# Optimization experiments

Hardware: AMD Instinct MI355X
Metric: run time of the kernel (lower is better)

Reference implementation:

```python
import jax
import jax.numpy as jnp
from jax import lax
import numpy as np

D_MODEL = 1024
BATCH = 8
SEQ = 8192
DEPTH = 2

GLA_HEADS = 4
GLA_DK = 64
GLA_DV = 128
GLA_GATE_RANK = 16
GLA_GATE_TEMP = 16.0
GLA_CHUNK = 64
NSA_HEADS = 8
NSA_KV_GROUPS = 2
NSA_HPG = NSA_HEADS // NSA_KV_GROUPS
NSA_DH = 64
NSA_CMP_BLOCK = 32
NSA_CMP_STRIDE = 16
NSA_CMP_HIDDEN = 128
NSA_SEL_BLOCK = 64
NSA_TOPN = 16
NSA_WINDOW = 512
NSA_QBLOCK = 128
NSA_BRANCHES = 3
SGU_WIDTH = 2 * D_MODEL
SGU_GROUPS = 8
SGU_CHUNK = 128
FFN_HIDDEN = 4 * D_MODEL
NORM_EPS = 1e-6
NEG_BIG = -1e30
POS_BIG = 1e30

EVEN_PROJ_SIZES = (GLA_HEADS * GLA_DK, GLA_HEADS * GLA_DK, GLA_HEADS * GLA_DV, GLA_GATE_RANK, GLA_HEADS * GLA_DV, NSA_HEADS * NSA_DH, NSA_KV_GROUPS * NSA_DH, NSA_KV_GROUPS * NSA_DH, NSA_KV_GROUPS * NSA_DH, NSA_KV_GROUPS * NSA_DH, NSA_KV_GROUPS * NSA_DH, NSA_KV_GROUPS * NSA_DH, NSA_HEADS * NSA_BRANCHES)
EVEN_PROJ_WIDTH = sum(EVEN_PROJ_SIZES)
EVEN_MIX_WIDTH = GLA_HEADS * GLA_DV + NSA_HEADS * NSA_DH


def _rms_norm(x, g):
    xf = x.astype(jnp.float32)
    y = xf * lax.rsqrt(jnp.mean(xf * xf, axis=-1, keepdims=True) + NORM_EPS)
    return (y * g).astype(x.dtype)


def _masked_softmax(s, mask):
    m = mask.astype(jnp.float32)
    s = jnp.where(mask, s, NEG_BIG)
    p = jnp.exp(s - jnp.max(s, axis=-1, keepdims=True)) * m
    return p / jnp.maximum(jnp.sum(p, axis=-1, keepdims=True), 1e-30)


def _squared_relu_mlp(x, w1, w2):
    h = jax.nn.relu(x @ w1)
    return (h * h) @ w2


def _gla(q, k, v, g_lr, r, w_gate, b_gate, norm_g):
    f32 = jnp.float32
    bsz, seq, _ = q.shape
    c = GLA_CHUNK
    nc = seq // c
    glog = jax.nn.log_sigmoid((g_lr @ w_gate + b_gate).astype(f32)) / GLA_GATE_TEMP

    def chunks(t, d):
        return t.astype(f32).reshape(bsz, nc, c, GLA_HEADS, d).transpose(0, 3, 1, 2, 4)

    qc = chunks(q, GLA_DK) * (GLA_DK ** -0.5)
    kc = chunks(k, GLA_DK)
    vc = chunks(v, GLA_DV)
    b = jnp.cumsum(chunks(glog, GLA_DK), axis=3)
    b_last = b[:, :, :, -1:, :]
    q_t = qc * jnp.exp(b)
    k_t = kc * jnp.exp(-b)
    k_end = kc * jnp.exp(b_last - b)
    causal = jnp.tril(jnp.ones((c, c), dtype=bool))
    a = jnp.where(causal, jnp.einsum('bhnid,bhnjd->bhnij', q_t, k_t), 0.0)
    o_intra = jnp.einsum('bhnij,bhnjv->bhniv', a, vc)
    ds = jnp.einsum('bhnjd,bhnjv->bhndv', k_end, vc)
    decay = jnp.exp(b_last[:, :, :, 0, :])

    def step(state, inp):
        dec, d = inp
        return dec[..., None] * state + d, state

    s0 = jnp.zeros((bsz, GLA_HEADS, GLA_DK, GLA_DV), f32)
    _, s_prev = lax.scan(step, s0, (jnp.moveaxis(decay, 2, 0), jnp.moveaxis(ds, 2, 0)))
    s_prev = jnp.moveaxis(s_prev, 0, 2)
    o = o_intra + jnp.einsum('bhnid,bhndv->bhniv', q_t, s_prev)
    o = o.transpose(0, 2, 3, 1, 4).reshape(bsz, seq, GLA_HEADS, GLA_DV)
    o = o * lax.rsqrt(jnp.mean(o * o, axis=-1, keepdims=True) + NORM_EPS) * norm_g
    o = o.reshape(bsz, seq, GLA_HEADS * GLA_DV) * jax.nn.silu(r.astype(f32))
    return o.astype(q.dtype)


def _nsa(q, kc, vc, ks, vs, kw, vw, gate_logits, cmp_pos, cmp_w1, cmp_w2):
    f32 = jnp.float32
    bsz, seq, _ = q.shape
    g_n, hpg, dh, qb_len, w = NSA_KV_GROUPS, NSA_HPG, NSA_DH, NSA_QBLOCK, NSA_WINDOW
    n_qb = seq // qb_len
    n_cmp = (seq - NSA_CMP_BLOCK) // NSA_CMP_STRIDE + 1
    n_sel = seq // NSA_SEL_BLOCK
    topn = min(NSA_TOPN, n_sel)
    scale = dh ** -0.5

    def kv_heads(t):
        return t.reshape(bsz, seq, g_n, dh)

    cmp_idx = jnp.arange(n_cmp)[:, None] * NSA_CMP_STRIDE + jnp.arange(NSA_CMP_BLOCK)[None, :]

    def compress(t, i):
        blocks = kv_heads(t)[:, cmp_idx] + cmp_pos[i][None, None, :, None, :]
        blocks = blocks.transpose(0, 3, 1, 2, 4).reshape(bsz, g_n, n_cmp, NSA_CMP_BLOCK * dh)
        return jax.nn.gelu(blocks @ cmp_w1[i]) @ cmp_w2[i]

    k_cmp = compress(kc, 0)
    v_cmp = compress(vc, 1)
    cmp_start = jnp.arange(n_cmp) * NSA_CMP_STRIDE
    cmp_end = cmp_start + NSA_CMP_BLOCK - 1
    sel_start = jnp.arange(n_sel) * NSA_SEL_BLOCK
    overlap = ((cmp_start[:, None] < sel_start[None, :] + NSA_SEL_BLOCK)
               & (cmp_start[:, None] + NSA_CMP_BLOCK > sel_start[None, :])).astype(f32)

    k_sel = kv_heads(ks).reshape(bsz, n_sel, NSA_SEL_BLOCK, g_n, dh).transpose(0, 3, 1, 2, 4)
    v_sel = kv_heads(vs).reshape(bsz, n_sel, NSA_SEL_BLOCK, g_n, dh).transpose(0, 3, 1, 2, 4)
    pad = ((0, 0), (0, 0), (w, 0), (0, 0))
    k_win = jnp.pad(kv_heads(kw).transpose(0, 2, 1, 3), pad)
    v_win = jnp.pad(kv_heads(vw).transpose(0, 2, 1, 3), pad)

    qb = (q * scale).reshape(bsz, n_qb, qb_len, g_n, hpg, dh).transpose(1, 0, 3, 4, 2, 5)
    gb = jax.nn.sigmoid(gate_logits.astype(f32)).reshape(bsz, n_qb, qb_len, g_n, hpg, NSA_BRANCHES)
    gb = gb.transpose(1, 0, 3, 4, 2, 5)
    b_ix = jnp.arange(bsz)[:, None, None, None]
    g_ix = jnp.arange(g_n)[None, :, None, None]
    within = jnp.arange(NSA_SEL_BLOCK)
    win_off = jnp.arange(qb_len + w)
    sel_j = jnp.arange(n_sel)

    def block(args):
        n, qn, gn = args
        t = n * qb_len + jnp.arange(qb_len)
        s_c = jnp.einsum('bghqd,bgcd->bghqc', qn, k_cmp).astype(f32)
        p_c = _masked_softmax(s_c, cmp_end[None, :] <= t[:, None])
        o_c = jnp.einsum('bghqc,bgcd->bghqd', p_c.astype(v_cmp.dtype), v_cmp)
        imp = jnp.einsum('bgqc,cj->bgqj', jnp.sum(p_c, axis=2), overlap)
        cur = t // NSA_SEL_BLOCK
        forced = (sel_j[None, :] == 0) | (sel_j[None, :] == cur[:, None]) | (sel_j[None, :] == cur[:, None] - 1)
        allowed = sel_start[None, :] <= t[:, None]
        score = jnp.where(forced, POS_BIG, jnp.where(allowed, imp, NEG_BIG))
        top_val, top_idx = lax.top_k(score, topn)
        blk_ok = top_val > 0.5 * NEG_BIG
        k_g = k_sel[b_ix, g_ix, top_idx]
        v_g = v_sel[b_ix, g_ix, top_idx]
        kpos = top_idx[..., None] * NSA_SEL_BLOCK + within
        ok = blk_ok[..., None] & (kpos <= t[None, None, :, None, None])
        s_s = jnp.einsum('bghqd,bgqnkd->bghqnk', qn, k_g).astype(f32)
        s_s = s_s.reshape(bsz, g_n, hpg, qb_len, topn * NSA_SEL_BLOCK)
        p_s = _masked_softmax(s_s, ok.reshape(bsz, g_n, 1, qb_len, topn * NSA_SEL_BLOCK))
        p_s = p_s.reshape(bsz, g_n, hpg, qb_len, topn, NSA_SEL_BLOCK).astype(v_g.dtype)
        o_s = jnp.einsum('bghqnk,bgqnkd->bghqd', p_s, v_g)
        k_w = lax.dynamic_slice_in_dim(k_win, n * qb_len, qb_len + w, axis=2)
        v_w = lax.dynamic_slice_in_dim(v_win, n * qb_len, qb_len + w, axis=2)
        kpos_w = n * qb_len - w + win_off
        ok_w = (kpos_w[None, :] >= 0) & (kpos_w[None, :] <= t[:, None]) & (kpos_w[None, :] > t[:, None] - w)
        s_w = jnp.einsum('bghqd,bgkd->bghqk', qn, k_w).astype(f32)
        p_w = _masked_softmax(s_w, ok_w)
        o_w = jnp.einsum('bghqk,bgkd->bghqd', p_w.astype(v_w.dtype), v_w)
        out = gn[..., 0:1] * o_c + gn[..., 1:2] * o_s + gn[..., 2:3] * o_w
        return out.astype(q.dtype)

    o = lax.map(block, (jnp.arange(n_qb), qb, gb))
    return o.transpose(1, 0, 4, 2, 3, 5).reshape(bsz, seq, NSA_HEADS * dh)


def _even_mixer(x, w_in, w_out, gla_w_gate, gla_b_gate, gla_norm, nsa_gate_b, nsa_cmp_pos, nsa_cmp_w1, nsa_cmp_w2):
    offsets = [int(o) for o in np.cumsum(EVEN_PROJ_SIZES)[:-1]]
    gq, gk, gv, glr, gr, nq, kc, vc, ks, vs, kw, vw, ng = jnp.split(x @ w_in, offsets, axis=-1)
    o_a = _gla(gq, gk, gv, glr, gr, gla_w_gate, gla_b_gate, gla_norm)
    o_b = _nsa(nq, kc, vc, ks, vs, kw, vw, ng + nsa_gate_b, nsa_cmp_pos, nsa_cmp_w1, nsa_cmp_w2)
    return jnp.concatenate([o_a, o_b], axis=-1) @ w_out


def _sgu_mixer(x, w_in, ln_g, ln_b, w_s, b_s, w_out):
    bsz, seq, _ = x.shape
    h = jax.nn.gelu(x @ w_in)
    u, v = jnp.split(h, 2, axis=-1)
    vf = v.astype(jnp.float32)
    mu = jnp.mean(vf, axis=-1, keepdims=True)
    var = jnp.mean((vf - mu) ** 2, axis=-1, keepdims=True)
    v = ((vf - mu) * lax.rsqrt(var + NORM_EPS) * ln_g + ln_b).astype(x.dtype)
    n_ch = seq // SGU_CHUNK
    v = v.reshape(bsz, n_ch, SGU_CHUNK, SGU_GROUPS, SGU_WIDTH // SGU_GROUPS)
    w_causal = jnp.where(jnp.tril(jnp.ones((SGU_CHUNK, SGU_CHUNK), dtype=bool)), w_s, 0.0)
    mixed = jnp.einsum('gts,bnsgc->bntgc', w_causal, v) + b_s.T[:, :, None]
    y = u * mixed.reshape(bsz, seq, SGU_WIDTH)
    return y @ w_out


def setup_inputs(seed: int = 0) -> dict:
    key = jax.random.key(seed)
    k = jax.random.split(key, 20)
    ne = (DEPTH + 1) // 2
    no = DEPTH // 2
    f32 = jnp.float32

    def normal(kk, shape):
        return jax.random.normal(kk, shape, f32)

    def dense(kk, shape, fan_in):
        return normal(kk, shape) * (fan_in ** -0.5)

    return {
        'x': normal(k[0], (BATCH, SEQ, D_MODEL)),
        'norm_g': 1.0 + 0.05 * normal(k[1], (DEPTH, 4, D_MODEL)),
        'ffn_w1': dense(k[2], (DEPTH, D_MODEL, FFN_HIDDEN), D_MODEL),
        'ffn_w2': dense(k[3], (DEPTH, FFN_HIDDEN, D_MODEL), FFN_HIDDEN),
        'e_w_in': dense(k[4], (ne, D_MODEL, EVEN_PROJ_WIDTH), D_MODEL),
        'e_w_out': dense(k[5], (ne, EVEN_MIX_WIDTH, D_MODEL), EVEN_MIX_WIDTH),
        'gla_w_gate': dense(k[6], (ne, GLA_GATE_RANK, GLA_HEADS * GLA_DK), GLA_GATE_RANK),
        'gla_b_gate': 0.1 * normal(k[7], (ne, GLA_HEADS * GLA_DK)),
        'gla_norm': 1.0 + 0.05 * normal(k[8], (ne, GLA_HEADS, GLA_DV)),
        'nsa_gate_b': 0.1 * normal(k[9], (ne, NSA_HEADS * NSA_BRANCHES)),
        'nsa_cmp_pos': 0.1 * normal(k[10], (ne, 2, NSA_CMP_BLOCK, NSA_DH)),
        'nsa_cmp_w1': dense(k[11], (ne, 2, NSA_CMP_BLOCK * NSA_DH, NSA_CMP_HIDDEN), NSA_CMP_BLOCK * NSA_DH),
        'nsa_cmp_w2': dense(k[12], (ne, 2, NSA_CMP_HIDDEN, NSA_DH), NSA_CMP_HIDDEN),
        'o_w_in': dense(k[13], (no, D_MODEL, 2 * SGU_WIDTH), D_MODEL),
        'o_ln_g': 1.0 + 0.05 * normal(k[14], (no, SGU_WIDTH)),
        'o_ln_b': 0.02 * normal(k[15], (no, SGU_WIDTH)),
        'o_w_s': dense(k[16], (no, SGU_GROUPS, SGU_CHUNK, SGU_CHUNK), SGU_CHUNK),
# ... rest of the reference not shown
```

## Files before the change

kernel.hip:

```cpp
#include <hip/hip_runtime.h>
#include <hip/hip_cooperative_groups.h>
#include <cstdio>
namespace cg = cooperative_groups;

#ifndef MEGA
#define MEGA 1
#endif
#ifndef PROBE
#define PROBE 0
#endif

typedef unsigned short bf16_t;
typedef short bf16x8 __attribute__((ext_vector_type(8)));
typedef short s16x4 __attribute__((ext_vector_type(4)));
typedef float f32x16 __attribute__((ext_vector_type(16)));
typedef float f32v2 __attribute__((ext_vector_type(2)));
typedef __bf16 bf16v2 __attribute__((ext_vector_type(2)));
typedef unsigned u32x4 __attribute__((ext_vector_type(4)));
typedef unsigned u32x2 __attribute__((ext_vector_type(2)));
#define DI __device__ __forceinline__
DI int tid_opaque() { int t = threadIdx.x; asm volatile("" : "+v"(t)); return t; }
#define TIDX tid_opaque()

constexpr int T_TOK = 65536, SEQ = 8192, DM = 1024;
constexpr int PW = 3072;
constexpr int C_GQ = 0, C_GK = 256, C_GV = 512, C_GLR = 1024, C_GR = 1040, C_NQ = 1552, C_KC = 2064, C_VC = 2192,
              C_KS = 2320, C_VS = 2448, C_KW = 2576, C_VW = 2704, C_NG = 2832;
constexpr float EPS = 1e-6f;
constexpr int NTHR = 512, WPB = 8, LDS_BYTES = 131072 + 64;
constexpr size_t MiB = 1024ull * 1024ull;
constexpr size_t W_FFN1_0 = 0, W_FFN1_1 = 8 * MiB, W_FFN2_0 = 16 * MiB, W_FFN2_1 = 24 * MiB, W_EIN = 32 * MiB, W_EOUT = 38 * MiB,
                 W_OIN = 40 * MiB, W_OOUT = 48 * MiB, W_CW1 = 52 * MiB, W_CW2 = 53 * MiB, W_BIAS1 = 53 * MiB + 65536,
                 W_CNT = 53 * MiB + 131072;
constexpr size_t R1 = 64 * MiB, R2 = 576 * MiB, R3 = 704 * MiB, R4 = 832 * MiB, R5 = 960 * MiB;
constexpr size_t R_KCMP = R5, R_VCMPT = R5 + 1 * MiB, R_VST = R5 + 2 * MiB, R_VWT = R5 + 18 * MiB, R_DECAY = R5 + 34 * MiB;

struct Params {
  const float* x; const float* norm_g; const float* ffn_w1; const float* ffn_w2; const float* e_w_in; const float* e_w_out;
  const float* gla_w_gate; const float* gla_b_gate; const float* gla_norm; const float* nsa_gate_b; const float* cmp_pos;
  const float* cmp_w1; const float* cmp_w2; const float* o_w_in; const float* o_ln_g; const float* o_ln_b; const float* o_w_s;
  const float* o_b_s; const float* o_w_out;
  float* out; char* ws;
};

DI int crow(int r, int kb) { return (r & 3) + 8 * (r >> 2) + 4 * kb; }
DI f32x16 mfma(bf16x8 a, bf16x8 b, f32x16 c) { return __builtin_amdgcn_mfma_f32_32x32x16_bf16(a, b, c, 0, 0, 0); }
DI unsigned pk2(float a, float b) { f32v2 v = {a, b}; bf16v2 r = __builtin_convertvector(v, bf16v2); return __builtin_bit_cast(unsigned, r); }
DI bf16_t f2bf(float a) { return (bf16_t)(pk2(a, 0.f) & 0xffffu); }
DI float bf2f(bf16_t u) { return __uint_as_float(((unsigned)u) << 16); }
DI float bflo(unsigned u) { return __uint_as_float(u << 16); }
DI float bfhi(unsigned u) { return __uint_as_float(u & 0xffff0000u); }
DI bf16x8 pack8(float a0, float a1, float a2, float a3, float a4, float a5, float a6, float a7) {
  u32x4 p; p[0] = pk2(a0, a1); p[1] = pk2(a2, a3); p[2] = pk2(a4, a5); p[3] = pk2(a6, a7);
  return __builtin_bit_cast(bf16x8, p);
}
DI bf16x8 ld2x4(const bf16_t* p) {
  s16x4 lo = *(const s16x4*)p; s16x4 hi = *(const s16x4*)(p + 8);
  return __builtin_shufflevector(lo, hi, 0, 1, 2, 3, 4, 5, 6, 7);
}
DI float wave_sum(float v) {
#pragma unroll
  for (int o = 32; o > 0; o >>= 1) v += __shfl_xor(v, o);
  return v;
}
DI f32x16 zero16() { f32x16 z;
#pragma unroll
  for (int i = 0; i < 16; ++i) z[i] = 0.f; return z; }
DI float gelu_tanh(float x) { float u = 1.5957691216f * (x + 0.044715f * x * x * x); return x / (1.f + __expf(-u)); }
DI float sigmoidf_(float x) { return 1.f / (1.f + __expf(-x)); }

DI void conv_weight(const float* __restrict__ src, bf16_t* __restrict__ dst, int K, int N, int Npad) {
  const long total = (long)Npad * (K >> 3);
  const long stride = (long)gridDim.x * blockDim.x;
  for (long i = (long)blockIdx.x * blockDim.x + TIDX; i < total; i += stride) {
    const int n = (int)(i % Npad); const int k8 = (int)(i / Npad);
    float v[8];
#pragma unroll
    for (int j = 0; j < 8; ++j) v[j] = (n < N) ? src[(size_t)(k8 * 8 + j) * N + n] : 0.f;
    u32x4 o; o[0] = pk2(v[0], v[1]); o[1] = pk2(v[2], v[3]); o[2] = pk2(v[4], v[5]); o[3] = pk2(v[6], v[7]);
    *(u32x4*)(dst + (size_t)n * K + k8 * 8) = o;
  }
}
// ... 51 lines not shown
      hv[k * 4 + 0] += mv[k * 4 + 0] * rs * gg.x; hv[k * 4 + 1] += mv[k * 4 + 1] * rs * gg.y;
      hv[k * 4 + 2] += mv[k * 4 + 2] * rs * gg.z; hv[k * 4 + 3] += mv[k * 4 + 3] * rs * gg.w;
      if (HOUT_F32) {
        float4 o; o.x = hv[k * 4 + 0]; o.y = hv[k * 4 + 1]; o.z = hv[k * 4 + 2]; o.w = hv[k * 4 + 3];
        ((float4*)(hout_f + (size_t)row * DM))[k * 64 + lane] = o;
      } else {
        u32x2 o; o[0] = pk2(hv[k * 4 + 0], hv[k * 4 + 1]); o[1] = pk2(hv[k * 4 + 2], hv[k * 4 + 3]);
        *(u32x2*)(hout_b + (size_t)row * DM + k * 256 + lane * 4) = o;
      }
    }
    if (xn) {
#pragma unroll
      for (int i = 0; i < 16; ++i) s2 += hv[i] * hv[i];
      s2 = wave_sum(s2);
      const float r2 = rsqrtf(s2 * (1.f / DM) + EPS);
#pragma unroll
      for (int k = 0; k < 4; ++k) {
        const float4 gg = ((const float4*)gnext)[k * 64 + lane];
        u32x2 o; o[0] = pk2(hv[k * 4 + 0] * r2 * gg.x, hv[k * 4 + 1] * r2 * gg.y); o[1] = pk2(hv[k * 4 + 2] * r2 * gg.z, hv[k * 4 + 3] * r2 * gg.w);
        *(u32x2*)(xn + (size_t)row * DM + k * 256 + lane * 4) = o;
      }
    }
  }
}

DI void phase_prep(const Params& P) {
  char* ws = P.ws;
  conv_weight(P.ffn_w1, (bf16_t*)(ws + W_FFN1_0), 1024, 4096, 4096);
  conv_weight(P.ffn_w1 + (size_t)1024 * 4096, (bf16_t*)(ws + W_FFN1_1), 1024, 4096, 4096);
  conv_weight(P.ffn_w2, (bf16_t*)(ws + W_FFN2_0), 4096, 1024, 1024);
  conv_weight(P.ffn_w2 + (size_t)1024 * 4096, (bf16_t*)(ws + W_FFN2_1), 4096, 1024, 1024);
  conv_weight(P.e_w_in, (bf16_t*)(ws + W_EIN), 1024, 2856, PW);
  conv_weight(P.e_w_out, (bf16_t*)(ws + W_EOUT), 1024, 1024, 1024);
  conv_weight(P.o_w_in, (bf16_t*)(ws + W_OIN), 1024, 4096, 4096);
  conv_weight(P.o_w_out, (bf16_t*)(ws + W_OOUT), 2048, 1024, 1024);
  conv_weight(P.cmp_w1, (bf16_t*)(ws + W_CW1), 2048, 128, 128);
  conv_weight(P.cmp_w1 + 2048 * 128, (bf16_t*)(ws + W_CW1) + 128 * 2048, 2048, 128, 128);
  conv_weight(P.cmp_w2, (bf16_t*)(ws + W_CW2), 128, 64, 64);
  conv_weight(P.cmp_w2 + 128 * 64, (bf16_t*)(ws + W_CW2) + 64 * 128, 128, 64, 64);
  const int lane = TIDX & 63, wave = TIDX >> 6;
  const int gw = blockIdx.x * WPB + wave;
  if (gw < 256) {
    const int i = gw >> 7, hid = gw & 127;
    float s = 0.f;
    for (int kk = lane; kk < 2048; kk += 64) s += P.cmp_pos[i * 2048 + kk] * P.cmp_w1[((size_t)i * 2048 + kk) * 128 + hid];
    s = wave_sum(s);
    if (lane == 0) ((float*)(ws + W_BIAS1))[gw] = s;
  }
  const int gt = blockIdx.x * blockDim.x + TIDX;
  if (gt < 16) ((unsigned*)(ws + W_CNT))[gt] = 0u;
  if (gt < 16 * 64) {
    const int bg = gt >> 6, d = gt & 63;
    ((bf16_t*)(ws + R_KCMP))[((size_t)bg * 512 + 511) * 64 + d] = 0;
    ((bf16_t*)(ws + R_VCMPT))[((size_t)bg * 64 + d) * 512 + 511] = 0;
  }
  prenorm_rows(P.x, P.norm_g, (bf16_t*)(ws + R2));
}

namespace pg8 {
#define PG8_LAS __attribute__((address_space(3)))
typedef float f32x4 __attribute__((ext_vector_type(4)));
constexpr int BM = 256, BK = 64, HALF = 128, HTB = HALF * BK * 2, STAGE_BYTES = 8 * HTB, NXCD = 8, WGM = 8;
DI int lds_byte(int r, int c) { const int st = (r >> 4) * 2 + (c >> 5), rr = r & 15, cc = c & 31, ob = rr * 64 + cc * 2; return st * 1024 + (ob ^ (((ob >> 9) & 1) << 5)); }
DI void stage_rc(int b, int& R, int& C) { const int st = b / 1024, sb = b % 1024, swz = sb ^ (((sb >> 9) & 1) << 5); R = (st >> 1) * 16 + swz / 64; C = (st & 1) * 32 + (swz % 64) / 2; }
DI int perm32(int rho) { const int n = rho >> 4, i = rho & 15; return 8 * (i >> 2) + 4 * n + (i & 3); }
struct Unit { int pm, pn; };
struct Gemm { const bf16_t* A; const bf16_t* Bt; int M, N, K; };
struct StaticOrder {
  int nM, nN, nwg, G, c;
  DI void init(int M, int N, int G_, int c_) { nM = M / BM; nN = N / BM; nwg = nM * nN; G = G_; c = c_; }
  DI bool next(int i, Unit& u) const {
    const long L = (long)i * G + c; if (L >= nwg) return false;
    int wgid = (int)L; { const int q = nwg / NXCD, r = nwg % NXCD, xcd = wgid % NXCD, off = wgid / NXCD; wgid = (xcd < r ? xcd * (q + 1) : r * (q + 1) + (xcd - r) * q) + off; }
    const int nig = WGM * nN, gid = wgid / nig, fm = gid * WGM, gsz = (nM - fm) < WGM ? (nM - fm) : WGM;
    u.pm = fm + ((wgid % nig) % gsz); u.pn = (wgid % nig) / gsz; return true;
  }
};
template <int ACT> struct EpiB {
  static constexpr bool PERM = true;
  bf16_t* O; int ldc;
  DI void operator()(const f32x4 (&acc)[2][2][4][2], const Unit& u, int wr, int wc, int fr, int fq) const {
    const int row0 = u.pm * BM + wr * 64 + fr; const int col0 = u.pn * BM + wc * 32 + 8 * fq;
#pragma unroll
    for (int ai = 0; ai < 2; ++ai)
#pragma unroll
      for (int m = 0; m < 4; ++m) {
        bf16_t* rowp = O + (size_t)(row0 + ai * HALF + m * 16) * ldc + col0;
#pragma unroll
        for (int bj = 0; bj < 2; ++bj) {
          f32x4 v0 = acc[ai][bj][m][0], v1 = acc[ai][bj][m][1];
          if (ACT == 1) {
#pragma unroll
            for (int j = 0; j < 4; ++j) { const float a = fmaxf(v0[j], 0.f), b = fmaxf(v1[j], 0.f); v0[j] = a * a; v1[j] = b * b; }
          }
          if (ACT == 2) {
#pragma unroll
            for (int j = 0; j < 4; ++j) { v0[j] = gelu_tanh(v0[j]); v1[j] = gelu_tanh(v1[j]); }
          }
          u32x4 w; w[0] = pk2(v0[0], v0[1]); w[1] = pk2(v0[2], v0[3]); w[2] = pk2(v1[0], v1[1]); w[3] = pk2(v1[2], v1[3]);
          *(u32x4*)(rowp + bj * HALF) = w;
        }
      }
  }
};

template <class Epi, class Sched>
DI void gemm_phase(PG8_LAS unsigned char* lds, const Gemm g, const Sched& S, const Epi& E) {
// ... 308 lines not shown
      float ov[4];
#pragma unroll
      for (int e = 0; e < 4; ++e) {
        const float a = it ? o1[gq * 4 + e] : o0[gq * 4 + e];
        ov[e] = a * rr * gv[e] * (rv[e] / (1.f + __expf(-rv[e])));
      }
      u32x2 o; o[0] = pk2(ov[0], ov[1]); o[1] = pk2(ov[2], ov[3]);
      *(u32x2*)(mix + t * DM + h * 128 + dv) = o;
    }
  }
  __syncthreads();
}

DI void nsa_compress_task(const Params& P, int task) {
  const bf16_t* proj = (const bf16_t*)(P.ws + R1);
  const int lane = TIDX & 63, l32 = lane & 31, kb = lane >> 5;
  const int ct = task & 15, g = (task >> 4) & 1, b = (task >> 5) & 7, br = task >> 8;
  const bf16_t* w1T = (const bf16_t*)(P.ws + W_CW1) + (size_t)br * 128 * 2048;
  const bf16_t* w2T = (const bf16_t*)(P.ws + W_CW2) + (size_t)br * 64 * 128;
  const float* bias1 = (const float*)(P.ws + W_BIAS1) + br * 128;
  const int c = ct * 32 + l32;
  const int cc = c < 511 ? c : 510;
  const bf16_t* src = proj + ((size_t)b * SEQ + cc * 16) * PW + (br ? C_VC : C_KC) + g * 64 + kb * 8;
  f32x16 acc[4];
#pragma unroll
  for (int i = 0; i < 4; ++i) acc[i] = zero16();
#pragma unroll 1
  for (int ks = 0; ks < 128; ++ks) {
    const int l = ks >> 2, dh0 = (ks & 3) * 16;
    const bf16x8 bf = *(const bf16x8*)(src + (size_t)l * PW + dh0);
#pragma unroll
    for (int ht = 0; ht < 4; ++ht) {
      const bf16x8 af = *(const bf16x8*)(w1T + (size_t)(ht * 32 + l32) * 2048 + ks * 16 + kb * 8);
      acc[ht] = mfma(af, bf, acc[ht]);
    }
  }
#pragma unroll
  for (int ht = 0; ht < 4; ++ht)
#pragma unroll
    for (int r = 0; r < 16; ++r) acc[ht][r] = gelu_tanh(acc[ht][r] + bias1[ht * 32 + crow(r, kb)]);
  f32x16 o[2]; o[0] = zero16(); o[1] = zero16();
#pragma unroll
  for (int ht = 0; ht < 4; ++ht)
#pragma unroll
    for (int s = 0; s < 2; ++s) {
      const bf16x8 hf = pack8(acc[ht][8 * s], acc[ht][8 * s + 1], acc[ht][8 * s + 2], acc[ht][8 * s + 3], acc[ht][8 * s + 4], acc[ht][8 * s + 5], acc[ht][8 * s + 6], acc[ht][8 * s + 7]);
#pragma unroll
      for (int dt = 0; dt < 2; ++dt) {
        const bf16x8 wf = ld2x4(w2T + (size_t)(dt * 32 + l32) * 128 + ht * 32 + 16 * s + 4 * kb);
        o[dt] = mfma(wf, hf, o[dt]);
      }
    }
  if (c < 511) {
    if (br == 0) {
      bf16_t* dst = (bf16_t*)(P.ws + R_KCMP) + ((size_t)(b * 2 + g) * 512 + c) * 64;
#pragma unroll
      for (int dt = 0; dt < 2; ++dt)
#pragma unroll
        for (int gq = 0; gq < 4; ++gq) {
          u32x2 u; u[0] = pk2(o[dt][gq * 4], o[dt][gq * 4 + 1]); u[1] = pk2(o[dt][gq * 4 + 2], o[dt][gq * 4 + 3]);
          *(u32x2*)(dst + dt * 32 + 8 * gq + 4 * kb) = u;
        }
    } else {
      bf16_t* dst = (bf16_t*)(P.ws + R_VCMPT) + (size_t)(b * 2 + g) * 64 * 512 + c;
#pragma unroll
      for (int dt = 0; dt < 2; ++dt)
#pragma unroll
        for (int r = 0; r < 16; ++r) dst[(size_t)(dt * 32 + crow(r, kb)) * 512] = f2bf(o[dt][r]);
    }
  }
}

DI void nsa_transpose_v(const Params& P) {
  const bf16_t* proj = (const bf16_t*)(P.ws + R1);
  const int total = 2 * 8 * 2 * 1024 * 64;
  for (int u = blockIdx.x * blockDim.x + TIDX; u < total; u += gridDim.x * blockDim.x) {
    const int dh = u & 63; int rest = u >> 6; const int t8 = rest & 1023; rest >>= 10;
    const int g = rest & 1, b = (rest >> 1) & 7, which = rest >> 4;
    const bf16_t* src = proj + ((size_t)b * SEQ + t8 * 8) * PW + (which ? C_VW : C_VS) + g * 64 + dh;
    bf16_t v[8];
#pragma unroll
    for (int j = 0; j < 8; ++j) v[j] = src[(size_t)j * PW];
    u32x4 o;
#pragma unroll
    for (int j = 0; j < 4; ++j) o[j] = (unsigned)v[2 * j] | ((unsigned)v[2 * j + 1] << 16);
    bf16_t* dst = (bf16_t*)(P.ws + (which ? R_VWT : R_VST)) + ((size_t)(b * 2 + g) * 64 + dh) * SEQ + t8 * 8;
    *(u32x4*)dst = o;
  }
}

DI f32x16 qk_tile(const bf16_t* krow, const bf16x8 (&qf)[4]) {
  f32x16 s = zero16();
#pragma unroll
  for (int i = 0; i < 4; ++i) { const bf16x8 kf = *(const bf16x8*)(krow + i * 16); s = mfma(kf, qf[i], s); }
  return s;
}

DI float half_max(float x) {
  const auto r = __builtin_amdgcn_permlane32_swap(__float_as_uint(x), __float_as_uint(x), false, false);
  return fmaxf(__uint_as_float(r[0]), __uint_as_float(r[1]));
}
DI float half_sum(float x) {
  const auto r = __builtin_amdgcn_permlane32_swap(__float_as_uint(x), __float_as_uint(x), false, false);
  return __uint_as_float(r[0]) + __uint_as_float(r[1]);
}
DI s16x4 lds_tr(const char* p) { return __builtin_amdgcn_ds_read_tr16_b64_v4i16((__attribute__((address_space(3))) s16x4*)p); }

template <bool EDGE>
DI void softmax_tile(f32x16& s, int k0, int tq, int lo, bool bit, int kb, f32x16& o0, f32x16& o1, float& m, float& l) {
  constexpr float CS = 0.125f * 1.4426950408889634f;
  float tmax = -1e30f;
  if (EDGE) {
#pragma unroll
    for (int r = 0; r < 16; ++r) {
      const int key = k0 + crow(r, kb);
      const bool vd = (key <= tq) && (key > lo);
      s[r] = vd ? s[r] * CS : -1e30f;
      tmax = fmaxf(tmax, s[r]);
    }
  } else {
#pragma unroll
// ... 62 lines not shown
  const int soff = (srow * 72 + schunk) * 2;
  u32x4 rk = *(const u32x4*)(kg + (size_t)st0 * 64 * PW), rv = *(const u32x4*)(vg + (size_t)st0 * 64 * PW);
  *(u32x4*)(smem + soff) = rk; *(u32x4*)(smem + 9216 + soff) = rv;
  __syncthreads();
  for (int st = st0; st <= st1; ++st) {
    const int cur = (st - st0) & 1;
    if (st < st1) { rk = *(const u32x4*)(kg + (size_t)(st + 1) * 64 * PW); rv = *(const u32x4*)(vg + (size_t)(st + 1) * 64 * PW); }
    const bf16_t* bK = (const bf16_t*)(smem + cur * 18432);
    const char* bV = smem + cur * 18432 + 9216;
    bool bit = true;
    if (!WIN) { const unsigned mw = st < 32 ? mk0 : (st < 64 ? mk1 : (st < 96 ? mk2 : mk3)); bit = (mw >> (st & 31)) & 1u; }
    const bool any = WIN ? true : (__ballot(bit) != 0ull);
#pragma unroll
    for (int tt = 0; tt < 2; ++tt) {
      const int kt = 2 * st + tt;
      const bool in_range = WIN ? (kt <= qt && kt >= qt - 16) : (kt <= qt);
      if (in_range && any) {
        const bool edge = WIN ? (kt == qt || kt == qt - 16) : (kt == qt);
        if (edge) attn_step2<true>(bK + tt * 32 * 72, bV + tt * 32 * 144, qa, qb, kt * 32, tq, WIN ? tq - 512 : -1, bit, lane, A, B);
        else attn_step2<false>(bK + tt * 32 * 72, bV + tt * 32 * 144, qa, qb, kt * 32, tq, WIN ? tq - 512 : -1, bit, lane, A, B);
      }
    }
    if (st < st1) { *(u32x4*)(smem + (cur ^ 1) * 18432 + soff) = rk; *(u32x4*)(smem + (cur ^ 1) * 18432 + 9216 + soff) = rv; }
    __syncthreads();
  }
}

DI void fold_partial(bf16_t* dst, float f, const f32x16& a0, const f32x16& a1, int kb) {
#pragma unroll
  for (int gq = 0; gq < 4; ++gq) {
    bf16_t* d0 = dst + 8 * gq + 4 * kb;
    bf16_t* d1 = d0 + 32;
    const u32x2 p0 = *(const u32x2*)d0, p1 = *(const u32x2*)d1;
    u32x2 u0, u1;
    u0[0] = pk2(bflo(p0[0]) + f * a0[gq * 4], bfhi(p0[0]) + f * a0[gq * 4 + 1]);
    u0[1] = pk2(bflo(p0[1]) + f * a0[gq * 4 + 2], bfhi(p0[1]) + f * a0[gq * 4 + 3]);
    u1[0] = pk2(bflo(p1[0]) + f * a1[gq * 4], bfhi(p1[0]) + f * a1[gq * 4 + 1]);
    u1[1] = pk2(bflo(p1[1]) + f * a1[gq * 4 + 2], bfhi(p1[1]) + f * a1[gq * 4 + 3]);
    *(u32x2*)d0 = u0; *(u32x2*)d1 = u1;
  }
}

DI void nsa_block(const Params& P, int b, int g, int qb, char* smem) {
  const int wv = __builtin_amdgcn_readfirstlane(TIDX >> 6);
  const int qt = qb * 8 + wv;
  float* imp = (float*)smem + wv * 4096;
  const bf16_t* proj = (const bf16_t*)(P.ws + R1);
  bf16_t* mix = (bf16_t*)(P.ws + R3);
  const int lane = TIDX & 63, l32 = lane & 31, kb = lane >> 5;
  const int t0 = qt * 32, tq = t0 + l32;
  const size_t tokq = (size_t)b * SEQ + tq;
  const bf16_t* qrow = proj + tokq * PW;
  const bf16_t* kcmp = (const bf16_t*)(P.ws + R_KCMP) + (size_t)(b * 2 + g) * 512 * 64;
  const bf16_t* vcmpT = (const bf16_t*)(P.ws + R_VCMPT) + (size_t)(b * 2 + g) * 64 * 512;
  const int nct = (qt >> 4) + 1;
  {
  for (int i = lane; i < 4096; i += 64) imp[i] = 0.f;
  for (int hh = 0; hh < 4; ++hh) {
    const int head = g * 4 + hh;
    bf16x8 qf[4];
#pragma unroll
    for (int i = 0; i < 4; ++i) qf[i] = *(const bf16x8*)(qrow + C_NQ + head * 64 + i * 16 + kb * 8);
    float m = -1e30f, l = 0.f;
    for (int ct = 0; ct < nct; ++ct) {
      f32x16 s = qk_tile(kcmp + (size_t)(ct * 32 + l32) * 64 + kb * 8, qf);
      float tmax = -1e30f;
#pragma unroll
      for (int r = 0; r < 16; ++r) {
        const int c = ct * 32 + crow(r, kb);
        const bool vd = (c * 16 + 31 <= tq);
        s[r] = vd ? s[r] * 0.125f : -1e30f;
        tmax = fmaxf(tmax, s[r]);
      }
      const float mn = fmaxf(m, tmax);
      float ps = 0.f;
#pragma unroll
      for (int r = 0; r < 16; ++r) ps += (s[r] > -5e29f) ? __expf(s[r] - mn) : 0.f;
      l = l * __expf(m - mn) + ps; m = mn;
    }
    const float mo = __shfl_xor(m, 32), lo_ = __shfl_xor(l, 32);
    const float M = fmaxf(m, mo);
    const float L = l * __expf(m - M) + lo_ * __expf(mo - M);
    const float invL = 1.f / fmaxf(L, 1e-30f);
    f32x16 o0 = zero16(), o1 = zero16();
    float carry = 0.f;
    for (int ct = 0; ct < nct; ++ct) {
      f32x16 s = qk_tile(kcmp + (size_t)(ct * 32 + l32) * 64 + kb * 8, qf);
#pragma unroll
      for (int r = 0; r < 16; ++r) {
        const int c = ct * 32 + crow(r, kb);
        const bool vd = (c * 16 + 31 <= tq);
        s[r] = vd ? __expf(s[r] * 0.125f - M) * invL : 0.f;
      }
      float y[4];
#pragma unroll
      for (int gi = 0; gi < 4; ++gi) y[gi] = __shfl_xor(s[4 * gi + 3], 32);
#pragma unroll
      for (int gi = 0; gi < 4; ++gi) {
        const float s4 = (s[4 * gi] + s[4 * gi + 1]) + (s[4 * gi + 2] + s[4 * gi + 3]);
        const float extra = kb ? y[gi] : (gi == 0 ? carry : y[gi > 0 ? gi - 1 : 0]);
        const int j = ct * 8 + 2 * gi + kb;
        imp[j * 32 + l32] += s4 + extra;
      }
      carry = y[3];
#pragma unroll
      for (int sI = 0; sI < 2; ++sI) {
        const bf16x8 pf = pack8(s[8 * sI], s[8 * sI + 1], s[8 * sI + 2], s[8 * sI + 3], s[8 * sI + 4], s[8 * sI + 5], s[8 * sI + 6], s[8 * sI + 7]);
        const bf16x8 va = ld2x4(vcmpT + (size_t)(l32)*512 + ct * 32 + 16 * sI + 4 * kb);
        const bf16x8 vb = ld2x4(vcmpT + (size_t)(32 + l32) * 512 + ct * 32 + 16 * sI + 4 * kb);
        o0 = mfma(va, pf, o0); o1 = mfma(vb, pf, o1);
      }
    }
    const float g0 = sigmoidf_(bf2f(qrow[C_NG + head * 3 + 0]) + P.nsa_gate_b[head * 3 + 0]);
#pragma unroll
    for (int gq = 0; gq < 4; ++gq) {
      u32x2 u0, u1;
      u0[0] = pk2(g0 * o0[gq * 4], g0 * o0[gq * 4 + 1]); u0[1] = pk2(g0 * o0[gq * 4 + 2], g0 * o0[gq * 4 + 3]);
      u1[0] = pk2(g0 * o1[gq * 4], g0 * o1[gq * 4 + 1]); u1[1] = pk2(g0 * o1[gq * 4 + 2], g0 * o1[gq * 4 + 3]);
      *(u32x2*)(mix + tokq * DM + 512 + head * 64 + 8 * gq + 4 * kb) = u0;
      *(u32x2*)(mix + tokq * DM + 512 + head * 64 + 32 + 8 * gq + 4 * kb) = u1;
    }
  }
  asm volatile("s_waitcnt lgkmcnt(0)" ::: "memory");
  __builtin_amdgcn_wave_barrier();
  }
  unsigned mk0 = 0, mk1 = 0, mk2 = 0, mk3 = 0;
  {
    const int cur = tq >> 6, jb = kb * 64;
    unsigned key[64];
#pragma unroll
    for (int i = 0; i < 64; ++i) {
      const int j = jb + i;
      const float v = imp[j * 32 + l32];
      const bool forced = (j == 0) || (j == cur) || (j == cur - 1);
      key[i] = forced ? 0xffffffffu : (j <= cur ? __float_as_uint(v) + 1u : 0u);
    }
    unsigned T = 0u;
#pragma unroll 1
    for (int bit = 31; bit >= 0; --bit) {
      const unsigned Tc = T | (1u << bit);
      int cnt = 0;
#pragma unroll
      for (int i = 0; i < 64; ++i) cnt += (key[i] >= Tc) ? 1 : 0;
      const auto r = __builtin_amdgcn_permlane32_swap((unsigned)cnt, (unsigned)cnt, false, false);
      cnt = (int)(r[0] + r[1]);
      T = (cnt >= 16) ? Tc : T;
    }
    int cgt = 0, ceq = 0;
#pragma unroll
    for (int i = 0; i < 64; ++i) { cgt += (key[i] > T) ? 1 : 0; ceq += (key[i] == T) ? 1 : 0; }
    const auto rg = __builtin_amdgcn_permlane32_swap((unsigned)cgt, (unsigned)cgt, false, false);
    const int need = 16 - (int)(rg[0] + rg[1]);
    const auto re = __builtin_amdgcn_permlane32_swap((unsigned)ceq, (unsigned)ceq, false, false);
    int running = kb ? (int)(re[0] + re[1]) - ceq : 0;
    unsigned mlo = 0u, mhi = 0u;
#pragma unroll
    for (int i = 0; i < 64; ++i) {
      const bool eq = key[i] == T;
      const bool sl = (key[i] != 0u) && ((key[i] > T) || (eq && running < need));
      running += eq ? 1 : 0;
      if (i < 32) mlo |= sl ? (1u << i) : 0u; else mhi |= sl ? (1u << (i - 32)) : 0u;
    }
    const auto rl = __builtin_amdgcn_permlane32_swap(mlo, mlo, false, false);
    const auto rh = __builtin_amdgcn_permlane32_swap(mhi, mhi, false, false);
    const unsigned olo = rl[0] ^ rl[1] ^ mlo, ohi = rh[0] ^ rh[1] ^ mhi;
    mk0 = kb ? olo : mlo; mk1 = kb ? ohi : mhi; mk2 = kb ? mlo : olo; mk3 = kb ? mhi : ohi;
  }
  asm volatile("" ::: "memory");
  __syncthreads();
  const bf16_t* ksel = proj + (size_t)b * SEQ * PW + C_KS + g * 64;
  const bf16_t* vsel = proj + (size_t)b * SEQ * PW + C_VS + g * 64;
  const bf16_t* kwin = proj + (size_t)b * SEQ * PW + C_KW + g * 64;
  const bf16_t* vwin = proj + (size_t)b * SEQ * PW + C_VW + g * 64;
  const int st1 = 4 * qb + 3, wst0 = qb > 2 ? 4 * qb - 8 : 0;
#pragma unroll 1
  for (int hp = 0; hp < 2; ++hp) {
    const int head = g * 4 + hp * 2;
    bf16x8 qa[4], qb_[4];
// ... 282 lines not shown
```

Before: 6.191 ms.

## Stage compressed K/V in LDS, pair heads per pass, store V row-major

The NSA compressed-branch attention now stages compressed K (and V) tiles into a padded LDS buffer that the whole workgroup shares. Previously each wave read them from global memory separately. Heads are processed two at a time so each K tile is reused for two query heads, and exp is switched to exp2 with the scale folded in. Compressed V is now written row-major with vectorized stores and read back through LDS transpose loads instead of strided scalar transposed writes. The cost is extra LDS, block-wide barriers, and every wave running the loop count of the block's largest query instead of its own.

```diff
diff --git a/kernel.hip b/kernel.hip
--- a/kernel.hip
+++ b/kernel.hip
@@ -27,7 +27,7 @@
 constexpr int C_GQ = 0, C_GK = 256, C_GV = 512, C_GLR = 1024, C_GR = 1040, C_NQ = 1552, C_KC = 2064, C_VC = 2192,
               C_KS = 2320, C_VS = 2448, C_KW = 2576, C_VW = 2704, C_NG = 2832;
 constexpr float EPS = 1e-6f;
-constexpr int NTHR = 512, WPB = 8, LDS_BYTES = 131072 + 64;
+constexpr int NTHR = 512, WPB = 8, LDS_CMP_STAGE = 131072 + 64, LDS_BYTES = 131072 + 64 + 18432;
 constexpr size_t MiB = 1024ull * 1024ull;
 constexpr size_t W_FFN1_0 = 0, W_FFN1_1 = 8 * MiB, W_FFN2_0 = 16 * MiB, W_FFN2_1 = 24 * MiB, W_EIN = 32 * MiB, W_EOUT = 38 * MiB,
                  W_OIN = 40 * MiB, W_OOUT = 48 * MiB, W_CW1 = 52 * MiB, W_CW2 = 53 * MiB, W_BIAS1 = 53 * MiB + 65536,
@@ -185,7 +185,7 @@
   if (gt < 16 * 64) {
     const int bg = gt >> 6, d = gt & 63;
     ((bf16_t*)(ws + R_KCMP))[((size_t)bg * 512 + 511) * 64 + d] = 0;
-    ((bf16_t*)(ws + R_VCMPT))[((size_t)bg * 64 + d) * 512 + 511] = 0;
+    ((bf16_t*)(ws + R_VCMPT))[((size_t)bg * 512 + 511) * 64 + d] = 0;
   }
   prenorm_rows(P.x, P.norm_g, (bf16_t*)(ws + R2));
 }
@@ -600,8 +600,8 @@
       }
     }
   if (c < 511) {
-    if (br == 0) {
-      bf16_t* dst = (bf16_t*)(P.ws + R_KCMP) + ((size_t)(b * 2 + g) * 512 + c) * 64;
+    {
+      bf16_t* dst = (bf16_t*)(P.ws + (br ? R_VCMPT : R_KCMP)) + ((size_t)(b * 2 + g) * 512 + c) * 64;
 #pragma unroll
       for (int dt = 0; dt < 2; ++dt)
 #pragma unroll
@@ -609,12 +609,6 @@
           u32x2 u; u[0] = pk2(o[dt][gq * 4], o[dt][gq * 4 + 1]); u[1] = pk2(o[dt][gq * 4 + 2], o[dt][gq * 4 + 3]);
           *(u32x2*)(dst + dt * 32 + 8 * gq + 4 * kb) = u;
         }
-    } else {
-      bf16_t* dst = (bf16_t*)(P.ws + R_VCMPT) + (size_t)(b * 2 + g) * 64 * 512 + c;
-#pragma unroll
-      for (int dt = 0; dt < 2; ++dt)
-#pragma unroll
-        for (int r = 0; r < 16; ++r) dst[(size_t)(dt * 32 + crow(r, kb)) * 512] = f2bf(o[dt][r]);
     }
   }
 }
@@ -783,78 +777,150 @@
   const size_t tokq = (size_t)b * SEQ + tq;
   const bf16_t* qrow = proj + tokq * PW;
   const bf16_t* kcmp = (const bf16_t*)(P.ws + R_KCMP) + (size_t)(b * 2 + g) * 512 * 64;
-  const bf16_t* vcmpT = (const bf16_t*)(P.ws + R_VCMPT) + (size_t)(b * 2 + g) * 64 * 512;
-  const int nct = (qt >> 4) + 1;
+  const bf16_t* vcmp = (const bf16_t*)(P.ws + R_VCMPT) + (size_t)(b * 2 + g) * 512 * 64;
+  const int nct = (qb >> 1) + 1;
+  const int nst = (nct + 1) >> 1;
+  for (int i = lane; i < 4096; i += 64) imp[i] = 0.f;
   {
-  for (int i = lane; i < 4096; i += 64) imp[i] = 0.f;
-  for (int hh = 0; hh < 4; ++hh) {
-    const int head = g * 4 + hh;
-    bf16x8 qf[4];
-#pragma unroll
-    for (int i = 0; i < 4; ++i) qf[i] = *(const bf16x8*)(qrow + C_NQ + head * 64 + i * 16 + kb * 8);
-    float m = -1e30f, l = 0.f;
-    for (int ct = 0; ct < nct; ++ct) {
-      f32x16 s = qk_tile(kcmp + (size_t)(ct * 32 + l32) * 64 + kb * 8, qf);
-      float tmax = -1e30f;
-#pragma unroll
-      for (int r = 0; r < 16; ++r) {
-        const int c = ct * 32 + crow(r, kb);
-        const bool vd = (c * 16 + 31 <= tq);
-        s[r] = vd ? s[r] * 0.125f : -1e30f;
-        tmax = fmaxf(tmax, s[r]);
-      }
-      const float mn = fmaxf(m, tmax);
-      float ps = 0.f;
-#pragma unroll
-      for (int r = 0; r < 16; ++r) ps += (s[r] > -5e29f) ? __expf(s[r] - mn) : 0.f;
-      l = l * __expf(m - mn) + ps; m = mn;
-    }
-    const float mo = __shfl_xor(m, 32), lo_ = __shfl_xor(l, 32);
-    const float M = fmaxf(m, mo);
-    const float L = l * __expf(m - M) + lo_ * __expf(mo - M);
-    const float invL = 1.f / fmaxf(L, 1e-30f);
-    f32x16 o0 = zero16(), o1 = zero16();
-    float carry = 0.f;
-    for (int ct = 0; ct < nct; ++ct) {
-      f32x16 s = qk_tile(kcmp + (size_t)(ct * 32 + l32) * 64 + kb * 8, qf);
-#pragma unroll
-      for (int r = 0; r < 16; ++r) {
-        const int c = ct * 32 + crow(r, kb);
-        const bool vd = (c * 16 + 31 <= tq);
-        s[r] = vd ? __expf(s[r] * 0.125f - M) * invL : 0.f;
-      }
-      float y[4];
-#pragma unroll
-      for (int gi = 0; gi < 4; ++gi) y[gi] = __shfl_xor(s[4 * gi + 3], 32);
-#pragma unroll
-      for (int gi = 0; gi < 4; ++gi) {
-        const float s4 = (s[4 * gi] + s[4 * gi + 1]) + (s[4 * gi + 2] + s[4 * gi + 3]);
-        const float extra = kb ? y[gi] : (gi == 0 ? carry : y[gi > 0 ? gi - 1 : 0]);
-        const int j = ct * 8 + 2 * gi + kb;
-        imp[j * 32 + l32] += s4 + extra;
-      }
-      carry = y[3];
-#pragma unroll
-      for (int sI = 0; sI < 2; ++sI) {
-        const bf16x8 pf = pack8(s[8 * sI], s[8 * sI + 1], s[8 * sI + 2], s[8 * sI + 3], s[8 * sI + 4], s[8 * sI + 5], s[8 * sI + 6], s[8 * sI + 7]);
-        const bf16x8 va = ld2x4(vcmpT + (size_t)(l32)*512 + ct * 32 + 16 * sI + 4 * kb);
-        const bf16x8 vb = ld2x4(vcmpT + (size_t)(32 + l32) * 512 + ct * 32 + 16 * sI + 4 * kb);
-        o0 = mfma(va, pf, o0); o1 = mfma(vb, pf, o1);
-      }
-    }
-    const float g0 = sigmoidf_(bf2f(qrow[C_NG + head * 3 + 0]) + P.nsa_gate_b[head * 3 + 0]);
-#pragma unroll
-    for (int gq = 0; gq < 4; ++gq) {
-      u32x2 u0, u1;
-      u0[0] = pk2(g0 * o0[gq * 4], g0 * o0[gq * 4 + 1]); u0[1] = pk2(g0 * o0[gq * 4 + 2], g0 * o0[gq * 4 + 3]);
-      u1[0] = pk2(g0 * o1[gq * 4], g0 * o1[gq * 4 + 1]); u1[1] = pk2(g0 * o1[gq * 4 + 2], g0 * o1[gq * 4 + 3]);
-      *(u32x2*)(mix + tokq * DM + 512 + head * 64 + 8 * gq + 4 * kb) = u0;
-      *(u32x2*)(mix + tokq * DM + 512 + head * 64 + 32 + 8 * gq + 4 * kb) = u1;
+    constexpr float CS = 0.125f * 1.4426950408889634f;
+    char* stg = smem + LDS_CMP_STAGE;
+    const int tid = TIDX;
+    const int srow = tid >> 3, schunk = (tid & 7) * 8, soff = (srow * 72 + schunk) * 2;
+    const int i16 = lane & 15, q4 = i16 >> 2, p4 = i16 & 3, gc = (lane >> 4) & 1;
+#pragma unroll 1
+    for (int hp = 0; hp < 2; ++hp) {
+      const int head = g * 4 + hp * 2;
+      bf16x8 qa[4], qb_[4];
+#pragma unroll
+      for (int i = 0; i < 4; ++i) {
+        qa[i] = *(const bf16x8*)(qrow + C_NQ + head * 64 + i * 16 + kb * 8);
+        qb_[i] = *(const bf16x8*)(qrow + C_NQ + (head + 1) * 64 + i * 16 + kb * 8);
+      }
+      float mA = -1e30f, lA = 0.f, mB = -1e30f, lB = 0.f;
+      u32x4 rk = *(const u32x4*)(kcmp + (size_t)srow * 64 + schunk), rv;
+      for (int st = 0; st < nst; ++st) {
+        *(u32x4*)(stg + soff) = rk;
+        __syncthreads();
+        if (st + 1 < nst) rk = *(const u32x4*)(kcmp + (size_t)((st + 1) * 64 + srow) * 64 + schunk);
+#pragma unroll
+        for (int tt = 0; tt < 2; ++tt) {
+          const int ct = 2 * st + tt;
+          if (ct < nct) {
+            const bf16_t* sKt = (const bf16_t*)stg + tt * 32 * 72;
+            f32x16 sa = zero16(), sb = zero16();
+#pragma unroll
+            for (int i = 0; i < 4; ++i) {
+              const bf16x8 kf = *(const bf16x8*)(sKt + l32 * 72 + i * 16 + kb * 8);
+              sa = mfma(kf, qa[i], sa); sb = mfma(kf, qb_[i], sb);
+            }
+            float tA = -1e30f, tB = -1e30f;
+#pragma unroll
+            for (int r = 0; r < 16; ++r) {
+              const int c = ct * 32 + crow(r, kb);
+              const bool vd = (c * 16 + 31 <= tq);
+              sa[r] = vd ? sa[r] * CS : -1e30f; sb[r] = vd ? sb[r] * CS : -1e30f;
+              tA = fmaxf(tA, sa[r]); tB = fmaxf(tB, sb[r]);
+            }
+            const float nA = fmaxf(mA, tA), nB = fmaxf(mB, tB);
+            float pA = 0.f, pB = 0.f;
+#pragma unroll
+            for (int r = 0; r < 16; ++r) {
+              pA += (sa[r] > -5e29f) ? __builtin_amdgcn_exp2f(sa[r] - nA) : 0.f;
+              pB += (sb[r] > -5e29f) ? __builtin_amdgcn_exp2f(sb[r] - nB) : 0.f;
+            }
+            lA = lA * __builtin_amdgcn_exp2f(mA - nA) + pA; mA = nA;
+            lB = lB * __builtin_amdgcn_exp2f(mB - nB) + pB; mB = nB;
+          }
+        }
+        __syncthreads();
+      }
+      float MA, iLA, MB, iLB;
+      {
+        const float mo = __shfl_xor(mA, 32), lo_ = __shfl_xor(lA, 32);
+        MA = fmaxf(mA, mo);
+        iLA = 1.f / fmaxf(lA * __builtin_amdgcn_exp2f(mA - MA) + lo_ * __builtin_amdgcn_exp2f(mo - MA), 1e-30f);
+        const float mo2 = __shfl_xor(mB, 32), lo2 = __shfl_xor(lB, 32);
+        MB = fmaxf(mB, mo2);
+        iLB = 1.f / fmaxf(lB * __builtin_amdgcn_exp2f(mB - MB) + lo2 * __builtin_amdgcn_exp2f(mo2 - MB), 1e-30f);
+      }
+      f32x16 oA0 = zero16(), oA1 = zero16(), oB0 = zero16(), oB1 = zero16();
+      float carry = 0.f;
+      rk = *(const u32x4*)(kcmp + (size_t)srow * 64 + schunk); rv = *(const u32x4*)(vcmp + (size_t)srow * 64 + schunk);
+      for (int st = 0; st < nst; ++st) {
+        *(u32x4*)(stg + soff) = rk; *(u32x4*)(stg + 9216 + soff) = rv;
+        __syncthreads();
+        if (st + 1 < nst) {
+          rk = *(const u32x4*)(kcmp + (size_t)((st + 1) * 64 + srow) * 64 + schunk);
+          rv = *(const u32x4*)(vcmp + (size_t)((st + 1) * 64 + srow) * 64 + schunk);
+        }
+#pragma unroll
+        for (int tt = 0; tt < 2; ++tt) {
+          const int ct = 2 * st + tt;
+          if (ct < nct) {
+            const bf16_t* sKt = (const bf16_t*)stg + tt * 32 * 72;
+            const char* sVt = stg + 9216 + tt * 32 * 144;
+            f32x16 sa = zero16(), sb = zero16();
+#pragma unroll
+            for (int i = 0; i < 4; ++i) {
+              const bf16x8 kf = *(const bf16x8*)(sKt + l32 * 72 + i * 16 + kb * 8);
+              sa = mfma(kf, qa[i], sa); sb = mfma(kf, qb_[i], sb);
+            }
+            bf16x8 vf[2][2];
+#pragma unroll
+            for (int dt = 0; dt < 2; ++dt)
+#pragma unroll
+              for (int sI = 0; sI < 2; ++sI) {
+                const char* vp = sVt + (16 * sI + 4 * kb + q4) * 144 + (dt * 32 + gc * 16 + 4 * p4) * 2;
+                const s16x4 lo4 = lds_tr(vp), hi4 = lds_tr(vp + 8 * 144);
+                vf[dt][sI] = __builtin_shufflevector(lo4, hi4, 0, 1, 2, 3, 4, 5, 6, 7);
+              }
+            f32x16 ps;
+#pragma unroll
+            for (int r = 0; r < 16; ++r) {
+              const int c = ct * 32 + crow(r, kb);
+              const bool vd = (c * 16 + 31 <= tq);
+              sa[r] = vd ? __builtin_amdgcn_exp2f(__builtin_fmaf(sa[r], CS, -MA)) * iLA : 0.f;
+              sb[r] = vd ? __builtin_amdgcn_exp2f(__builtin_fmaf(sb[r], CS, -MB)) * iLB : 0.f;
+              ps[r] = sa[r] + sb[r];
+            }
+            float y[4];
+#pragma unroll
+            for (int gi = 0; gi < 4; ++gi) y[gi] = __shfl_xor(ps[4 * gi + 3], 32);
+#pragma unroll
+            for (int gi = 0; gi < 4; ++gi) {
+              const float s4 = (ps[4 * gi] + ps[4 * gi + 1]) + (ps[4 * gi + 2] + ps[4 * gi + 3]);
+              const float extra = kb ? y[gi] : (gi == 0 ? carry : y[gi > 0 ? gi - 1 : 0]);
+              const int j = ct * 8 + 2 * gi + kb;
+              imp[j * 32 + l32] += s4 + extra;
+            }
+            carry = y[3];
+#pragma unroll
+            for (int sI = 0; sI < 2; ++sI) {
+              const bf16x8 pa = pack8(sa[8 * sI], sa[8 * sI + 1], sa[8 * sI + 2], sa[8 * sI + 3], sa[8 * sI + 4], sa[8 * sI + 5], sa[8 * sI + 6], sa[8 * sI + 7]);
+              const bf16x8 pb = pack8(sb[8 * sI], sb[8 * sI + 1], sb[8 * sI + 2], sb[8 * sI + 3], sb[8 * sI + 4], sb[8 * sI + 5], sb[8 * sI + 6], sb[8 * sI + 7]);
+              oA0 = mfma(vf[0][sI], pa, oA0); oA1 = mfma(vf[1][sI], pa, oA1);
+              oB0 = mfma(vf[0][sI], pb, oB0); oB1 = mfma(vf[1][sI], pb, oB1);
+            }
+          }
+        }
+        __syncthreads();
+      }
+      const float gA = sigmoidf_(bf2f(qrow[C_NG + head * 3 + 0]) + P.nsa_gate_b[head * 3 + 0]);
+      const float gB = sigmoidf_(bf2f(qrow[C_NG + (head + 1) * 3 + 0]) + P.nsa_gate_b[(head + 1) * 3 + 0]);
+#pragma unroll
+      for (int gq = 0; gq < 4; ++gq) {
+        u32x2 u0, u1, u2, u3;
+        u0[0] = pk2(gA * oA0[gq * 4], gA * oA0[gq * 4 + 1]); u0[1] = pk2(gA * oA0[gq * 4 + 2], gA * oA0[gq * 4 + 3]);
+        u1[0] = pk2(gA * oA1[gq * 4], gA * oA1[gq * 4 + 1]); u1[1] = pk2(gA * oA1[gq * 4 + 2], gA * oA1[gq * 4 + 3]);
+        u2[0] = pk2(gB * oB0[gq * 4], gB * oB0[gq * 4 + 1]); u2[1] = pk2(gB * oB0[gq * 4 + 2], gB * oB0[gq * 4 + 3]);
+        u3[0] = pk2(gB * oB1[gq * 4], gB * oB1[gq * 4 + 1]); u3[1] = pk2(gB * oB1[gq * 4 + 2], gB * oB1[gq * 4 + 3]);
+        bf16_t* d = mix + tokq * DM + 512 + head * 64 + 8 * gq + 4 * kb;
+        *(u32x2*)d = u0; *(u32x2*)(d + 32) = u1; *(u32x2*)(d + 64) = u2; *(u32x2*)(d + 96) = u3;
+      }
     }
   }
   asm volatile("s_waitcnt lgkmcnt(0)" ::: "memory");
   __builtin_amdgcn_wave_barrier();
-  }
   unsigned mk0 = 0, mk1 = 0, mk2 = 0, mk3 = 0;
   {
     const int cur = tq >> 6, jb = kb * 64;
```

Result: faster. 5.979 ms (-3.4%).
